# Kernel tuning notes

Hardware: AMD Instinct MI355X
Metric: run time of the kernel (lower is better)

The kernel has to match this reference:

```python
"""Two layers of a hybrid chunk-causal streaming encoder (parallel head groups: Mamba-2 SSD || chunked gMLP spatial gating, then a gated ConvFFN), run for two request groups that share the same weights.

Inputs:
  x_prompt       (BATCH, SEQ, D_MODEL)         first SEQ frames of BATCH new streams (positions 0..SEQ-1)
  x_sample       (DEC_BATCH, DEC_SEQ, D_MODEL) next DEC_SEQ frames of DEC_BATCH running streams (positions PAST_LEN..)
  state_ssd_conv (DEPTH, DEC_BATCH, SSD_CONV-1, D_XBC)  last 3 pre-conv x/B/C rows of the SSD short conv
  state_ssd      (DEPTH, DEC_BATCH, SSD_HEADS, SSD_HEAD_DIM, D_STATE)  SSD recurrent state
  state_ffn_conv (DEPTH, DEC_BATCH, FFN_CONV-1, 2*D_FF)  last 2 up-projected rows of the ConvFFN depthwise conv
  followed by the per-layer weights (leading DEPTH axis) and the final norm gain.
Outputs (tuple):
  y_prompt        (BATCH, SEQ, D_MODEL)
  y_sample        (DEC_BATCH, DEC_SEQ, D_MODEL)
  new_p_ssd_conv  (DEPTH, BATCH, SSD_CONV-1, D_XBC)
  new_p_ssd       (DEPTH, BATCH, SSD_HEADS, SSD_HEAD_DIM, D_STATE)
  new_p_ffn_conv  (DEPTH, BATCH, FFN_CONV-1, 2*D_FF)
  new_s_ssd_conv  (DEPTH, DEC_BATCH, SSD_CONV-1, D_XBC)
  new_s_ssd       (DEPTH, DEC_BATCH, SSD_HEADS, SSD_HEAD_DIM, D_STATE)
  new_s_ffn_conv  (DEPTH, DEC_BATCH, FFN_CONV-1, 2*D_FF)
  new_s_gmlp_v    (DEPTH, DEC_BATCH, DEC_SEQ, D_GMLP)  normalised v rows of the new (partial) 128-position gMLP chunk
"""
import jax, jax.numpy as jnp
from jax import lax
import numpy as np

D_MODEL = 2048
BATCH = 4
SEQ = 2048
DEPTH = 2
DEC_BATCH = 32
DEC_SEQ = 16

CHUNK = 64
D_MIX = 2 * D_MODEL
D_SSD = D_MIX // 2
SSD_HEAD_DIM = 64
SSD_HEADS = D_SSD // SSD_HEAD_DIM
SSD_GROUPS = 8
SSD_HEADS_PER_GROUP = SSD_HEADS // SSD_GROUPS
D_STATE = 128
SSD_CONV = 4
D_XBC = D_SSD + 2 * SSD_GROUPS * D_STATE
D_GMLP = D_MIX - D_SSD
GMLP_GROUPS = 8
GMLP_GROUP_DIM = D_GMLP // GMLP_GROUPS
GMLP_CHUNK = 128
D_IN = D_SSD + D_XBC + SSD_HEADS + 2 * D_GMLP
D_FF = 5632
FFN_CONV = 3
EPS = 1e-6


def _rmsnorm(x, w):
    xf = x.astype(jnp.float32)
    y = xf * lax.rsqrt(jnp.mean(xf * xf, axis=-1, keepdims=True) + EPS)
    return (y * w.astype(jnp.float32)).astype(x.dtype)


def _group_rmsnorm(x, w, groups):
    shp = x.shape
    xf = x.astype(jnp.float32).reshape(shp[:-1] + (groups, shp[-1] // groups))
    y = xf * lax.rsqrt(jnp.mean(xf * xf, axis=-1, keepdims=True) + EPS)
    return y.reshape(shp) * w.astype(jnp.float32)


def _causal_dwconv(x, buf, w, b):
    k = w.shape[0]
    L = x.shape[1]
    xp = jnp.concatenate([buf.astype(x.dtype), x], axis=1)
    y = xp[:, 0:L] * w[0] + b
    for i in range(1, k):
        y = y + xp[:, i:i + L] * w[i]
    return y, xp[:, L:]


def _ssd_scan(x, dt, a, bm, cm, h0, block):
    """Mamba-2 SSD, per-token recurrence h_t = exp(dt_t a) h_{t-1} + dt_t x_t B_t^T, y_t = h_t C_t,
    evaluated blockwise (quadratic within a block, state passed between blocks).
    x (b,L,H,P), dt (b,L,H), a (H,), bm/cm (b,L,G,N), h0 (b,H,P,N); all float32."""
    bsz, L = x.shape[0], x.shape[1]
    nc = L // block
    G, E, P, N = SSD_GROUPS, SSD_HEADS_PER_GROUP, SSD_HEAD_DIM, D_STATE
    xc = x.reshape(bsz, nc, block, G, E, P)
    dtc = dt.reshape(bsz, nc, block, G, E)
    bc = bm.reshape(bsz, nc, block, G, N)
    cc = cm.reshape(bsz, nc, block, G, N)
    acs = jnp.cumsum(dtc * a.reshape(G, E), axis=2)
    xdt = xc * dtc[..., None]
    causal = jnp.tril(jnp.ones((block, block), dtype=bool))
    seg = acs[:, :, :, None] - acs[:, :, None, :]
    decay = jnp.exp(jnp.where(causal[:, :, None, None], seg, -jnp.inf))
    cb = jnp.einsum('bcign,bcjgn->bcijg', cc, bc)
    y_diag = jnp.einsum('bcijge,bcjgep->bcigep', cb[..., None] * decay, xdt)
    decay_end = jnp.exp(acs[:, :, -1:] - acs)
    states = jnp.einsum('bcjgn,bcjgep->bcgepn', bc, xdt * decay_end[..., None])
    chunk_decay = jnp.exp(acs[:, :, -1])

    def step(h, inp):
        s, d = inp
        return d[..., None, None] * h + s, h

    h_final, h_prev = lax.scan(step, h0.reshape(bsz, G, E, P, N),
                               (jnp.moveaxis(states, 1, 0), jnp.moveaxis(chunk_decay, 1, 0)))
    h_prev = jnp.moveaxis(h_prev, 0, 1)
    y_off = jnp.einsum('bcign,bcgepn->bcigep', cc, h_prev) * jnp.exp(acs)[..., None]
    y = (y_diag + y_off).reshape(bsz, L, SSD_HEADS, P)
    return y, h_final.reshape(bsz, SSD_HEADS, P, N)


def _spatial_gate(u, v_n, w_s, b_s):
    bsz, L, _ = v_n.shape
    blk = min(GMLP_CHUNK, L)
    nc = L // blk
    vc = v_n.reshape(bsz, nc, blk, GMLP_GROUPS, GMLP_GROUP_DIM)
    pos = jnp.arange(blk)
    mask = (pos[None, :] // CHUNK) <= (pos[:, None] // CHUNK)
    w = jnp.where(mask[None], w_s[:, :blk, :blk], 0)
    s = jnp.einsum('gij,bcjgd->bcigd', w, vc) + b_s[:, :blk].T[None, None, :, :, None]
    return u * s.reshape(bsz, L, D_GMLP)


def _trunk_layer(x, conv_buf, h0, ffn_buf, norm1_w, w_in, ssd_conv_w, ssd_conv_b, dt_bias, a_log,
                 ssd_d, ssd_norm_w, gmlp_norm_w, gmlp_w_s, gmlp_b_s, w_out, norm2_w, w_up,
                 ffn_conv_w, ffn_conv_b, w_down):
    bsz, L, _ = x.shape
    f32 = jnp.float32
    h = _rmsnorm(x, norm1_w)
    proj = jnp.einsum('bld,de->ble', h, w_in)
    s1 = D_SSD
    s2 = s1 + D_XBC
    s3 = s2 + SSD_HEADS
    s4 = s3 + D_GMLP
    z, xbc, dt_raw, u, v = proj[..., :s1], proj[..., s1:s2], proj[..., s2:s3], proj[..., s3:s4], proj[..., s4:]
    xbc, new_conv = _causal_dwconv(xbc, conv_buf, ssd_conv_w, ssd_conv_b)
    xbc = jax.nn.silu(xbc).astype(f32)
    xs = xbc[..., :D_SSD].reshape(bsz, L, SSD_HEADS, SSD_HEAD_DIM)
    bm = xbc[..., D_SSD:D_SSD + SSD_GROUPS * D_STATE].reshape(bsz, L, SSD_GROUPS, D_STATE)
    cm = xbc[..., D_SSD + SSD_GROUPS * D_STATE:].reshape(bsz, L, SSD_GROUPS, D_STATE)
    dt = jax.nn.softplus(dt_raw.astype(f32) + dt_bias.astype(f32))
    a = -jnp.exp(a_log.astype(f32))
    y, h_new = _ssd_scan(xs, dt, a, bm, cm, h0.astype(f32), min(CHUNK, L))
    y = y + ssd_d.astype(f32)[:, None] * xs
    y = y.reshape(bsz, L, D_SSD) * jax.nn.silu(z.astype(f32))
    y_ssd = _group_rmsnorm(y, ssd_norm_w, SSD_GROUPS).astype(x.dtype)
    u = jax.nn.gelu(u)
    v_n = _group_rmsnorm(jax.nn.gelu(v), gmlp_norm_w, GMLP_GROUPS).astype(x.dtype)
    y_gmlp = _spatial_gate(u, v_n, gmlp_w_s, gmlp_b_s).astype(x.dtype)
    mix = jnp.concatenate([y_ssd, y_gmlp], axis=-1)
    x = x + jnp.einsum('ble,ed->bld', mix, w_out)
    h = _rmsnorm(x, norm2_w)
    up = jnp.einsum('bld,df->blf', h, w_up)
    up, new_ffn = _causal_dwconv(up, ffn_buf, ffn_conv_w, ffn_conv_b)
    g, val = up[..., :D_FF], up[..., D_FF:]
    x = x + jnp.einsum('blf,fd->bld', jax.nn.silu(g) * val, w_down)
    return x, new_conv, h_new, new_ffn, v_n


def setup_inputs(seed: int = 0) -> dict:
    key = jax.random.key(seed)
    ks = jax.random.split(key, 24)
    f32 = jnp.float32
    nrm = lambda k, shp, s: jax.random.normal(k, shp, f32) * s
    dt0 = jnp.exp(jax.random.uniform(ks[8], (DEPTH, SSD_HEADS), f32, np.log(1e-3), np.log(1e-1)))
    return {
        'x_prompt': nrm(ks[0], (BATCH, SEQ, D_MODEL), 1.0),
        'x_sample': nrm(ks[1], (DEC_BATCH, DEC_SEQ, D_MODEL), 1.0),
        'state_ssd_conv': nrm(ks[2], (DEPTH, DEC_BATCH, SSD_CONV - 1, D_XBC), 1.0),
        'state_ssd': nrm(ks[3], (DEPTH, DEC_BATCH, SSD_HEADS, SSD_HEAD_DIM, D_STATE), 0.1),
        'state_ffn_conv': nrm(ks[4], (DEPTH, DEC_BATCH, FFN_CONV - 1, 2 * D_FF), 1.0),
        'norm1_w': 1.0 + nrm(ks[5], (DEPTH, D_MODEL), 0.02),
        'w_in': nrm(ks[6], (DEPTH, D_MODEL, D_IN), D_MODEL ** -0.5),
        'ssd_conv_w': nrm(ks[7], (DEPTH, SSD_CONV, D_XBC), 0.5),
        'ssd_conv_b': nrm(ks[9], (DEPTH, D_XBC), 0.02),
        'dt_bias': dt0 + jnp.log(-jnp.expm1(-dt0)),
        'a_log': jnp.log(jax.random.uniform(ks[10], (DEPTH, SSD_HEADS), f32, 1.0, 16.0)),
        'ssd_d': 1.0 + nrm(ks[11], (DEPTH, SSD_HEADS), 0.1),
        'ssd_norm_w': 1.0 + nrm(ks[12], (DEPTH, D_SSD), 0.02),
        'gmlp_norm_w': 1.0 + nrm(ks[13], (DEPTH, D_GMLP), 0.02),
        'gmlp_w_s': nrm(ks[14], (DEPTH, GMLP_GROUPS, GMLP_CHUNK, GMLP_CHUNK), GMLP_CHUNK ** -0.5),
        'gmlp_b_s': 1.0 + nrm(ks[15], (DEPTH, GMLP_GROUPS, GMLP_CHUNK), 0.1),
        'w_out': nrm(ks[16], (DEPTH, D_MIX, D_MODEL), D_MIX ** -0.5),
        'norm2_w': 1.0 + nrm(ks[17], (DEPTH, D_MODEL), 0.02),
        'w_up': nrm(ks[18], (DEPTH, D_MODEL, 2 * D_FF), D_MODEL ** -0.5),
        'ffn_conv_w': nrm(ks[19], (DEPTH, FFN_CONV, 2 * D_FF), 0.6),
        'ffn_conv_b': nrm(ks[20], (DEPTH, 2 * D_FF), 0.02),
        'w_down': nrm(ks[21], (DEPTH, D_FF, D_MODEL), D_FF ** -0.5),
        'final_norm_w': 1.0 + nrm(ks[22], (D_MODEL,), 0.02),
    }


def reference(x_prompt, x_sample, state_ssd_conv, state_ssd, state_ffn_conv, norm1_w, w_in, ssd_conv_w,
              ssd_conv_b, dt_bias, a_log, ssd_d, ssd_norm_w, gmlp_norm_w, gmlp_w_s, gmlp_b_s, w_out,
              norm2_w, w_up, ffn_conv_w, ffn_conv_b, w_down, final_norm_w):
    bp = x_prompt.shape[0]
    yp, ys = x_prompt, x_sample
    p_conv, p_ssd, p_ffn = [], [], []
    s_conv, s_ssd, s_ffn, s_v = [], [], [], []
    for l in range(DEPTH):
        lw = (norm1_w[l], w_in[l], ssd_conv_w[l], ssd_conv_b[l], dt_bias[l], a_log[l], ssd_d[l],
              ssd_norm_w[l], gmlp_norm_w[l], gmlp_w_s[l], gmlp_b_s[l], w_out[l], norm2_w[l], w_up[l],
              ffn_conv_w[l], ffn_conv_b[l], w_down[l])
        yp, c, hs, f, _ = _trunk_layer(
            yp,
            jnp.zeros((bp, SSD_CONV - 1, D_XBC), yp.dtype),
            jnp.zeros((bp, SSD_HEADS, SSD_HEAD_DIM, D_STATE), jnp.float32),
            jnp.zeros((bp, FFN_CONV - 1, 2 * D_FF), yp.dtype),
            *lw)
        p_conv.append(c)
        p_ssd.append(hs)
        p_ffn.append(f)
        ys, c, hs, f, vn = _trunk_layer(ys, state_ssd_conv[l], state_ssd[l], state_ffn_conv[l], *lw)
        s_conv.append(c)
        s_ssd.append(hs)
        s_ffn.append(f)
        s_v.append(vn)
    yp = _rmsnorm(yp, final_norm_w)
    ys = _rmsnorm(ys, final_norm_w)
    return (yp, ys, jnp.stack(p_conv), jnp.stack(p_ssd), jnp.stack(p_ffn),
            jnp.stack(s_conv), jnp.stack(s_ssd), jnp.stack(s_ffn), jnp.stack(s_v))
```

## Files before the change

kernel.hip:

```cpp
#include <hip/hip_runtime.h>
#include <hip/hip_cooperative_groups.h>
#include <cstdio>
namespace cg = cooperative_groups;

#define LAS __attribute__((address_space(3)))
typedef unsigned short bf16_t;
typedef short bf16x8 __attribute__((ext_vector_type(8)));
typedef float f32x4 __attribute__((ext_vector_type(4)));
typedef unsigned u32x4 __attribute__((ext_vector_type(4)));
typedef unsigned u32x2 __attribute__((ext_vector_type(2)));

constexpr int TP = 8192, TS = 512, T = 8704;
constexpr int DM = 2048, NPROJ = 10240, NINP = 10496, DIN = 10272;
constexpr int DMIX = 4096, DFF = 5632, DUP = 11264;
constexpr float EPS = 1e-6f;
constexpr size_t WS_WIN = 0;
constexpr size_t WS_WOUT = WS_WIN + (size_t)NINP * DM * 2;
constexpr size_t WS_WUP = WS_WOUT + (size_t)DM * DMIX * 2;
constexpr size_t WS_WDN = WS_WUP + (size_t)DUP * DM * 2;
constexpr size_t WS_X = WS_WDN + (size_t)DM * DFF * 2;
constexpr size_t WS_H = WS_X + (size_t)T * DM * 4;
constexpr size_t WS_PROJ = WS_H + (size_t)T * DM * 2;
constexpr size_t WS_MIX = WS_PROJ + (size_t)T * DUP * 2;
constexpr size_t WS_DT = WS_MIX + (size_t)T * DFF * 2;
constexpr size_t WS_SSQ = WS_DT + (size_t)T * 32 * 4;
constexpr size_t WS_END = WS_SSQ + (size_t)T * 32 * 4;
constexpr size_t O_YP = 0, O_PCONV = 17825792, O_PSSD = 17924096, O_PFFN = 20021248, O_SCONV = 20201472, O_SSSD = 20987904, O_SFFN = 37765120, O_SV = 39206912;
constexpr int LDS_BYTES = 131072;

struct Params { const float* in[23]; float* out; unsigned char* ws; };
typedef const unsigned char __attribute__((address_space(4)))* kaptr_t;
#define KA_INIT kaptr_t ka_ = (kaptr_t)__builtin_amdgcn_kernarg_segment_ptr(); asm volatile("" : "+s"(ka_))
#define PIN(i) (*(const float* const __attribute__((address_space(4)))*)(ka_ + 8 * (i)))
#define POUT ((float*)PIN(23))
#define PWS ((unsigned char*)PIN(24))
#define TID_INIT int tid = threadIdx.x; asm volatile("" : "+v"(tid))
enum { I_XP = 0, I_XS, I_SCONV, I_SSSD, I_SFFN, I_N1W, I_WIN, I_CW, I_CB, I_DTB, I_ALOG, I_D, I_SNW, I_GNW, I_GWS, I_GBS, I_WOUT, I_N2W, I_WUP, I_FCW, I_FCB, I_WDN, I_FNW };

__device__ __forceinline__ float bf2f(bf16_t b) { return __uint_as_float(((unsigned)b) << 16); }
__device__ __forceinline__ unsigned pk2(float lo, float hi) { unsigned r; asm volatile("v_cvt_pk_bf16_f32 %0, %1, %2" : "=v"(r) : "v"(lo), "v"(hi)); return r; }
__device__ __forceinline__ bf16_t f2bf(float f) { return (bf16_t)(pk2(f, 0.f) & 0xffffu); }
__device__ __forceinline__ void unpack8(u32x4 v, float* f) {
#pragma unroll
    for (int i = 0; i < 4; ++i) { f[2 * i] = __uint_as_float(v[i] << 16); f[2 * i + 1] = __uint_as_float(v[i] & 0xffff0000u); }
}
__device__ __forceinline__ u32x4 pack8(const float* f) { u32x4 r; r.x = pk2(f[0], f[1]); r.y = pk2(f[2], f[3]); r.z = pk2(f[4], f[5]); r.w = pk2(f[6], f[7]); return r; }
__device__ __forceinline__ float silu_f(float x) { return x / (1.0f + __expf(-x)); }
__device__ __forceinline__ float gelu_f(float x) { const float t = 1.5957691216057308f * (x + 0.044715f * x * x * x); return x / (1.0f + __expf(-t)); }
__device__ __forceinline__ float softplus_f(float x) { return x > 20.f ? x : __logf(1.0f + __expf(x)); }
__device__ __forceinline__ float wave_sum(float v) {
#pragma unroll
    for (int o = 32; o > 0; o >>= 1) v += __shfl_xor(v, o);
    return v;
}

namespace pg8 {
constexpr int BM = 256, BK = 64, HALF = 128, HTB = HALF * BK * 2, NXCD = 8, WGM = 8;
__device__ __forceinline__ int lds_byte(int r, int c) { const int st = (r >> 4) * 2 + (c >> 5), rr = r & 15, cc = c & 31, ob = rr * 64 + cc * 2; return st * 1024 + (ob ^ (((ob >> 9) & 1) << 5)); }
__device__ __forceinline__ void stage_rc(int b, int& R, int& C) { const int st = b / 1024, sb = b % 1024, swz = sb ^ (((sb >> 9) & 1) << 5); R = (st >> 1) * 16 + swz / 64; C = (st & 1) * 32 + (swz % 64) / 2; }
__device__ __forceinline__ int perm32(int rho) { const int n = rho >> 4, i = rho & 15; return 8 * (i >> 2) + 4 * n + (i & 3); }
struct Unit { int pm, pn; };
struct Gemm { const bf16_t* A; const bf16_t* Bt; int M, N, K; };
struct StaticOrder {
    int nM, nN, nwg, G, c;
    __device__ void init(int M, int N, int G_, int c_) { nM = M / BM; nN = N / BM; nwg = nM * nN; G = G_; c = c_; }
    __device__ bool next(int i, Unit& u) const {
        const long L = (long)i * G + c; if (L >= nwg) return false;
        int wgid = (int)L; { const int q = nwg / NXCD, r = nwg % NXCD, xcd = wgid % NXCD, off = wgid / NXCD; wgid = (xcd < r ? xcd * (q + 1) : r * (q + 1) + (xcd - r) * q) + off; }
        const int nig = WGM * nN, gid = wgid / nig, fm = gid * WGM, gsz = (nM - fm) < WGM ? (nM - fm) : WGM;
        u.pm = fm + ((wgid % nig) % gsz); u.pn = (wgid % nig) / gsz; return true;
    }
};
template <class Epi>
__device__ __forceinline__ void gemm_phase(LAS unsigned char* lds, const Gemm g, const StaticOrder& S, const Epi& E) {
    int tid = threadIdx.x; asm volatile("" : "+v"(tid));
    const int wid = __builtin_amdgcn_readfirstlane(tid >> 6), lane = tid & 63, wr = wid >> 2, wc = wid & 3, fr = lane & 15, fq = lane >> 4;
    int K = __builtin_amdgcn_readfirstlane(g.K); asm volatile("" : "+s"(K));
    const int nt = K / BK;
    unsigned voffA[2], voffB[2];
#pragma unroll
    for (int i = 0; i < 2; ++i) { int R, C; stage_rc(tid * 16 + i * 8192, R, C); const int Rb = (R & ~31) + perm32(R & 31);
        voffA[i] = (unsigned)(R * K + C) * 2u; voffB[i] = (unsigned)(Rb * K + C) * 2u; }
    const size_t kstep = (size_t)(BK * 2);
    const size_t hstep = (size_t)HALF * K * 2;
    const size_t tstep = 2 * hstep;
    const unsigned ldsw = (unsigned)wid * 1024u;
    const int aoff = lds_byte(wr * 64 + fr, fq * 8), boff = lds_byte(wc * 32 + fr, fq * 8);
#define PG8_SA(b, h) (((b) * 2 + (h)) * HTB)
#define PG8_SB(b, h) ((4 + (b) * 2 + (h)) * HTB)
#define PG8_STAGE(bufoff, gbase, voff) do { _Pragma("unroll") for (int _i = 0; _i < 2; ++_i) \
        __builtin_amdgcn_global_load_lds((const unsigned*)((const char*)(gbase) + (voff)[_i]), (LAS unsigned*)(lds + (bufoff) + ldsw + _i * 8192), 16, 0, 0); } while (0)
#define PG8_LDA(dst, b, h) do { _Pragma("unroll") for (int m = 0; m < 4; ++m) _Pragma("unroll") for (int k = 0; k < 2; ++k) dst[m][k] = *(const LAS bf16x8*)(lds + PG8_SA(b, h) + aoff + m * 2048 + k * 1024); } while (0)
#define PG8_LDB(dst, b, h) do { _Pragma("unroll") for (int n = 0; n < 2; ++n) _Pragma("unroll") for (int k = 0; k < 2; ++k) dst[n][k] = *(const LAS bf16x8*)(lds + PG8_SB(b, h) + boff + n * 2048 + k * 1024); } while (0)
#define PG8_MMA(ai, bj, At, Bt) do { __builtin_amdgcn_s_setprio(1); _Pragma("unroll") for (int m = 0; m < 4; ++m) _Pragma("unroll") for (int n = 0; n < 2; ++n) _Pragma("unroll") for (int k = 0; k < 2; ++k) \
        acc[ai][bj][m][n] = __builtin_amdgcn_mfma_f32_16x16x32_bf16(Bt[n][k], At[m][k], acc[ai][bj][m][n], 0, 0, 0); __builtin_amdgcn_s_setprio(0); } while (0)
#define PG8_WAIT_V(n) asm volatile("s_waitcnt vmcnt(" #n ")" ::: "memory")
#define PG8_WAIT_L(n) asm volatile("s_waitcnt lgkmcnt(" #n ")" ::: "memory")
#define PG8_BAR __builtin_amdgcn_s_barrier()
#define PG8_SCHED __builtin_amdgcn_sched_barrier(0)
    Unit cur, nxt; int ui = 0;
    if (!S.next(0, cur)) return;
    f32x4 acc[2][2][4][2];
#pragma unroll
    for (int a = 0; a < 2; ++a)
#pragma unroll
        for (int b = 0; b < 2; ++b)
#pragma unroll
            for (int m = 0; m < 4; ++m)
#pragma unroll
                for (int n = 0; n < 2; ++n) acc[a][b][m][n] = (f32x4){0.f, 0.f, 0.f, 0.f};
    bf16x8 At[4][2], B0[2][2], B1[2][2];
    const char* cA = (const char*)g.A + (size_t)cur.pm * tstep; const char* cB = (const char*)g.Bt + (size_t)cur.pn * tstep;
    PG8_STAGE(PG8_SB(0, 0), cB, voffB); PG8_STAGE(PG8_SA(0, 0), cA, voffA); PG8_STAGE(PG8_SB(0, 1), cB + hstep, voffB); PG8_STAGE(PG8_SA(0, 1), cA + hstep, voffA);
    if (wr == 1) PG8_BAR;
    PG8_WAIT_V(4); PG8_BAR;
    PG8_STAGE(PG8_SB(1, 0), cB + kstep, voffB); PG8_STAGE(PG8_SA(1, 0), cA + kstep, voffA); PG8_STAGE(PG8_SB(1, 1), cB + hstep + kstep, voffB);
    PG8_WAIT_V(6); PG8_BAR;
    for (;;) {
        const bool has_next = S.next(ui + 1, nxt);
        const char* nA = has_next ? (const char*)g.A + (size_t)nxt.pm * tstep : cA; const char* nB = has_next ? (const char*)g.Bt + (size_t)nxt.pn * tstep : cB;
        for (int t = 0; t < nt; t += 2) {
            const bool last = (t == nt - 2);
            const char* a1 = cA + (size_t)(t + 1) * kstep;
            const char* a2 = last ? nA : cA + (size_t)(t + 2) * kstep; const char* b2 = last ? nB : cB + (size_t)(t + 2) * kstep;
            const char* a3 = a2 + kstep; const char* b3 = b2 + kstep;
            PG8_LDB(B0, 0, 0); PG8_SCHED; PG8_LDA(At, 0, 0); PG8_STAGE(PG8_SA(1, 1), a1 + hstep, voffA);
            PG8_WAIT_L(8); PG8_BAR; PG8_WAIT_L(0); PG8_MMA(0, 0, At, B0); PG8_BAR; PG8_SCHED;
            PG8_LDB(B1, 0, 1); PG8_STAGE(PG8_SB(0, 0), b2, voffB);
            PG8_BAR; PG8_WAIT_L(0); PG8_MMA(0, 1, At, B1); PG8_BAR;
            PG8_LDA(At, 0, 1); PG8_STAGE(PG8_SA(0, 0), a2, voffA);
            PG8_BAR; PG8_WAIT_L(0); PG8_MMA(1, 0, At, B0); PG8_BAR; PG8_SCHED;
            PG8_STAGE(PG8_SB(0, 1), b2 + hstep, voffB);
            PG8_WAIT_V(6); PG8_BAR; PG8_MMA(1, 1, At, B1); PG8_BAR;
            PG8_LDB(B0, 1, 0); PG8_SCHED; PG8_LDA(At, 1, 0); PG8_STAGE(PG8_SA(0, 1), a2 + hstep, voffA);
            PG8_WAIT_L(8); PG8_BAR; PG8_WAIT_L(0); PG8_MMA(0, 0, At, B0); PG8_BAR; PG8_SCHED;
            PG8_LDB(B1, 1, 1); PG8_STAGE(PG8_SB(1, 0), b3, voffB);
            PG8_BAR; PG8_WAIT_L(0); PG8_MMA(0, 1, At, B1); PG8_BAR;
            PG8_LDA(At, 1, 1); PG8_STAGE(PG8_SA(1, 0), a3, voffA);
            PG8_BAR; PG8_WAIT_L(0); PG8_MMA(1, 0, At, B0); PG8_BAR; PG8_SCHED;
            PG8_STAGE(PG8_SB(1, 1), b3 + hstep, voffB);
            PG8_WAIT_V(6); PG8_BAR; PG8_MMA(1, 1, At, B1); PG8_BAR;
        }
        E(acc, cur, wr, wc, fr, fq);
        if (!has_next) break;
#pragma unroll
        for (int a = 0; a < 2; ++a)
#pragma unroll
            for (int b = 0; b < 2; ++b)
#pragma unroll
                for (int m = 0; m < 4; ++m)
#pragma unroll
                    for (int n = 0; n < 2; ++n) acc[a][b][m][n] = (f32x4){0.f, 0.f, 0.f, 0.f};
        cur = nxt; cA = nA; cB = nB; ++ui;
    }
    PG8_WAIT_V(0);
    if (wr == 0) PG8_BAR;
    PG8_BAR;
#undef PG8_SA
#undef PG8_SB
#undef PG8_STAGE
#undef PG8_LDA
#undef PG8_LDB
#undef PG8_MMA
#undef PG8_WAIT_V
#undef PG8_WAIT_L
#undef PG8_BAR
#undef PG8_SCHED
}
}
using pg8::Unit;

struct EpiG1 {
    bf16_t* P; float* DT; const float* dtb;
    __device__ __forceinline__ void operator()(const f32x4 (&acc)[2][2][4][2], const Unit& u, int wr, int wc, int fr, int fq) const {
        const int row0 = u.pm * 256 + wr * 64 + fr;
        if (u.pn < 40) {
            const int mode = u.pn < 8 ? 1 : (u.pn < 24 ? 0 : 2);
            const int col0 = u.pn * 256 + wc * 32 + 8 * fq;
#pragma unroll
            for (int ai = 0; ai < 2; ++ai)
#pragma unroll
                for (int m = 0; m < 4; ++m) { bf16_t* rowp = P + (size_t)(row0 + ai * 128 + m * 16) * NPROJ + col0;
#pragma unroll
                    for (int bj = 0; bj < 2; ++bj) { float v[8];
#pragma unroll
                        for (int j = 0; j < 4; ++j) { v[j] = acc[ai][bj][m][0][j]; v[4 + j] = acc[ai][bj][m][1][j]; }
                        if (mode == 1) {
#pragma unroll
                            for (int j = 0; j < 8; ++j) v[j] = silu_f(v[j]); }
                        else if (mode == 2) {
#pragma unroll
                            for (int j = 0; j < 8; ++j) v[j] = gelu_f(v[j]); }
                        *(u32x4*)(rowp + bj * 128) = pack8(v); } }
        } else if (wc == 0) {
#pragma unroll
            for (int ai = 0; ai < 2; ++ai)
#pragma unroll
                for (int m = 0; m < 4; ++m) { float* rowp = DT + (size_t)(row0 + ai * 128 + m * 16) * 32 + 8 * fq;
#pragma unroll
                    for (int n = 0; n < 2; ++n) { f32x4 o;
#pragma unroll
                        for (int j = 0; j < 4; ++j) o[j] = softplus_f(acc[ai][0][m][n][j] + dtb[8 * fq + 4 * n + j]);
                        *(f32x4*)(rowp + 4 * n) = o; } }
        }
    }
};
struct EpiX {
    float* X;
    __device__ __forceinline__ void operator()(const f32x4 (&acc)[2][2][4][2], const Unit& u, int wr, int wc, int fr, int fq) const {
        const int row0 = u.pm * 256 + wr * 64 + fr, col0 = u.pn * 256 + wc * 32 + 8 * fq;
#pragma unroll
        for (int ai = 0; ai < 2; ++ai)
#pragma unroll
            for (int m = 0; m < 4; ++m) { float* rowp = X + (size_t)(row0 + ai * 128 + m * 16) * DM + col0;
#pragma unroll
                for (int bj = 0; bj < 2; ++bj) { f32x4* q = (f32x4*)(rowp + bj * 128); f32x4 a = q[0], b = q[1]; q[0] = a + acc[ai][bj][m][0]; q[1] = b + acc[ai][bj][m][1]; } }
    }
};
struct EpiUp {
    bf16_t* U;
    __device__ __forceinline__ void operator()(const f32x4 (&acc)[2][2][4][2], const Unit& u, int wr, int wc, int fr, int fq) const {
        const int row0 = u.pm * 256 + wr * 64 + fr, col0 = u.pn * 256 + wc * 32 + 8 * fq;
#pragma unroll
        for (int ai = 0; ai < 2; ++ai)
#pragma unroll
            for (int m = 0; m < 4; ++m) { bf16_t* rowp = U + (size_t)(row0 + ai * 128 + m * 16) * DUP + col0;
#pragma unroll
                for (int bj = 0; bj < 2; ++bj) { u32x4 w; w.x = pk2(acc[ai][bj][m][0][0], acc[ai][bj][m][0][1]); w.y = pk2(acc[ai][bj][m][0][2], acc[ai][bj][m][0][3]);
                    w.z = pk2(acc[ai][bj][m][1][0], acc[ai][bj][m][1][1]); w.w = pk2(acc[ai][bj][m][1][2], acc[ai][bj][m][1][3]); *(u32x4*)(rowp + bj * 128) = w; } }
    }
};

__device__ __forceinline__ int map_col(int n, int mode) {
    if (mode == 0) return n;
    if (n < 6144) return n; if (n < 10240) return n + 32; if (n < 10272) return n - 10240 + 6144; return -1;
}
__device__ __forceinline__ void convert_w(const float* __restrict__ src, int K, int Nsrc, bf16_t* __restrict__ dst, int Ndst, int mode, unsigned char* shm) {
    float* tile = (float*)shm;
    TID_INIT;
    const int ntn = Ndst / 64, ntk = K / 64, ntile = ntn * ntk;
    const int tkk = tid >> 4, tn4 = tid & 15, wn = tid >> 3, wk8 = tid & 7;
    for (int t = blockIdx.x; t < ntile; t += gridDim.x) {
        const int tn = t % ntn, tk = t / ntn, n0 = tn * 64, k0 = tk * 64;
        const int sc = map_col(n0 + 4 * tn4, mode);
#pragma unroll
        for (int i = 0; i < 2; ++i) { const int k = tkk + 32 * i; f32x4 v = (f32x4){0.f, 0.f, 0.f, 0.f};
            if (sc >= 0) v = *(const f32x4*)(src + (size_t)(k0 + k) * Nsrc + sc);
#pragma unroll
            for (int j = 0; j < 4; ++j) tile[k * 65 + 4 * tn4 + j] = v[j]; }
        __syncthreads();
        float f[8];
#pragma unroll
        for (int j = 0; j < 8; ++j) f[j] = tile[(8 * wk8 + j) * 65 + wn];
        *(u32x4*)(dst + (size_t)(n0 + wn) * K + k0 + 8 * wk8) = pack8(f);
        __syncthreads();
    }
}

template <int MODE>
__device__ __forceinline__ void phase_norm(const Params& p, const float* __restrict__ w) {
    KA_INIT; TID_INIT;
    const int lane = tid & 63, gw = blockIdx.x * 8 + (tid >> 6), nw = gridDim.x * 8;
    float* X = (float*)(PWS + WS_X); bf16_t* H = (bf16_t*)(PWS + WS_H);
    for (int row = gw; row < T; row += nw) {
        const float* src = MODE == 0 ? (row < TP ? PIN(I_XP) + (size_t)row * DM : PIN(I_XS) + (size_t)(row - TP) * DM) : X + (size_t)row * DM;
        f32x4 v[8]; float ss = 0.f;
#pragma unroll
        for (int i = 0; i < 8; ++i) { v[i] = *(const f32x4*)(src + i * 256 + lane * 4); ss += v[i][0] * v[i][0] + v[i][1] * v[i][1] + v[i][2] * v[i][2] + v[i][3] * v[i][3]; }
        ss = wave_sum(ss);
        const float rstd = rsqrtf(ss * (1.0f / DM) + EPS);
#pragma unroll
        for (int i = 0; i < 8; ++i) { const int c = i * 256 + lane * 4; const f32x4 wv = *(const f32x4*)(w + c);
            if (MODE == 0) *(f32x4*)(X + (size_t)row * DM + c) = v[i];
            f32x4 o = v[i] * rstd * wv;
            if (MODE == 2) *(f32x4*)(POUT + O_YP + (size_t)row * DM + c) = o;
            else { u32x2 pk; pk.x = pk2(o[0], o[1]); pk.y = pk2(o[2], o[3]); *(u32x2*)(H + (size_t)row * DM + c) = pk; } }
    }
}

__device__ __forceinline__ bf16x8 ldfrag(const bf16_t* base, int ld, int row0, int k0, int lane) { return *(const bf16x8*)(base + (row0 + (lane & 15)) * ld + k0 + (lane >> 4) * 8); }
__device__ __forceinline__ f32x4 mma16(bf16x8 x, bf16x8 y, f32x4 c) { return __builtin_amdgcn_mfma_f32_16x16x32_bf16(x, y, c, 0, 0, 0); }

__device__ __forceinline__ void ssd_chain(const Params& p, int l, bool sample, int seq, int hd, unsigned char* shm) {
    KA_INIT; TID_INIT;
    const int lane = tid & 63, w = tid >> 6, r = lane & 15, q = lane >> 4;
    bf16_t* Cs = (bf16_t*)(shm + 0);
    bf16_t* Bs = (bf16_t*)(shm + 17408);
    bf16_t* BT = (bf16_t*)(shm + 34816);
    bf16_t* XT = (bf16_t*)(shm + 53248);
    bf16_t* Ms = (bf16_t*)(shm + 62464);
    bf16_t* Hs = (bf16_t*)(shm + 71680);
    float* dts = (float*)(shm + 89088);
    float* acss = dts + 64; float* scs = acss + 64; float* part = scs + 64;
    const bf16_t* proj = (const bf16_t*)(PWS + WS_PROJ); const float* DT = (const float*)(PWS + WS_DT);
    bf16_t* mix = (bf16_t*)(PWS + WS_MIX); float* ssq = (float*)(PWS + WS_SSQ);
    const int g = hd >> 2, nchunk = sample ? 1 : 32, nvalid = sample ? 16 : 64;
    const int rowbase = sample ? TP + seq * 16 : seq * 2048;
    const float Dh = PIN(I_D)[l * 32 + hd];
    const float a_neg = -__expf(PIN(I_ALOG)[l * 32 + hd]);
    const float* cw = PIN(I_CW) + (size_t)l * 4 * 4096; const float* cb = PIN(I_CB) + (size_t)l * 4096;
    const int ib = w >> 1, pb0 = 2 * (w & 1), pbS = w >> 1, nb0 = 4 * (w & 1);
    f32x4 hacc[4];
    {
        const size_t hoff = ((size_t)((l * 32 + seq) * 32 + hd) * 64 + 16 * pbS + r) * 128;
#pragma unroll
        for (int tt = 0; tt < 4; ++tt) {
            f32x4 h = (f32x4){0.f, 0.f, 0.f, 0.f};
            if (sample) h = *(const f32x4*)(PIN(I_SSSD) + hoff + 16 * (nb0 + tt) + 4 * q);
            hacc[tt] = h;
            u32x2 pk; pk.x = pk2(h[0], h[1]); pk.y = pk2(h[2], h[3]);
            *(u32x2*)(Hs + (16 * pbS + r) * 136 + 16 * (nb0 + tt) + 4 * q) = pk;
        }
    }
    for (int c = 0; c < nchunk; ++c) {
        const int R0 = rowbase + c * 64;
        if (w < 5) {
            const int t = lane;
#pragma unroll 1
            for (int it = 0; it < 8; ++it) {
                const int cv = w * 8 + it;
                const int ch = cv < 8 ? hd * 64 + cv * 8 : (cv < 24 ? 2048 + g * 128 + (cv - 8) * 8 : 3072 + g * 128 + (cv - 24) * 8);
                float raw[4][8];
#pragma unroll
                for (int k = 0; k < 4; ++k) {
                    const int tt = t - 3 + k;
#pragma unroll
                    for (int j = 0; j < 8; ++j) raw[k][j] = 0.f;
                    if (tt >= 0) { if (tt < nvalid) unpack8(*(const u32x4*)(proj + (size_t)(R0 + tt) * NPROJ + 2048 + ch), raw[k]); }
                    else if (sample) { const float* sp = PIN(I_SCONV) + ((size_t)(l * 32 + seq) * 3 + (3 + tt)) * 4096 + ch; const f32x4 a = *(const f32x4*)sp, b = *(const f32x4*)(sp + 4);
// ... 186 lines not shown
    }
}

__device__ __forceinline__ void phase_e2(const Params& p, int l) {
    KA_INIT; TID_INIT;
    const bf16_t* up = (const bf16_t*)(PWS + WS_PROJ); bf16_t* act = (bf16_t*)(PWS + WS_MIX);
    const float* fw = PIN(I_FCW) + (size_t)l * 3 * DUP; const float* fb = PIN(I_FCB) + (size_t)l * DUP;
    const int nth = gridDim.x * 512;
    for (int idx = blockIdx.x * 512 + tid; idx < 544 * 704; idx += nth) {
        const int f8 = idx % 704, rb = idx / 704, r0 = rb * 16, ch = f8 * 8;
        const bool sample = r0 >= TP; const int s = (r0 - TP) >> 4;
        const bool seqstart = sample || ((r0 & 2047) == 0);
        const bool seqend = sample || ((r0 & 2047) == 2032);
        float wg[3][8], wl[3][8], bg[8], bl[8];
#pragma unroll
        for (int k = 0; k < 3; ++k)
#pragma unroll
            for (int j = 0; j < 8; ++j) { wg[k][j] = fw[k * DUP + ch + j]; wl[k][j] = fw[k * DUP + DFF + ch + j]; }
#pragma unroll
        for (int j = 0; j < 8; ++j) { bg[j] = fb[ch + j]; bl[j] = fb[DFF + ch + j]; }
        float pg[2][8], pl[2][8];
#pragma unroll
        for (int k = 0; k < 2; ++k) {
#pragma unroll
            for (int j = 0; j < 8; ++j) { pg[k][j] = 0.f; pl[k][j] = 0.f; }
            if (!seqstart) { unpack8(*(const u32x4*)(up + (size_t)(r0 - 2 + k) * DUP + ch), pg[k]); unpack8(*(const u32x4*)(up + (size_t)(r0 - 2 + k) * DUP + DFF + ch), pl[k]); }
            else if (sample) { const float* sp = PIN(I_SFFN) + ((size_t)(l * 32 + s) * 2 + k) * DUP + ch;
#pragma unroll
                for (int j = 0; j < 8; ++j) { pg[k][j] = sp[j]; pl[k][j] = sp[DFF + j]; } }
        }
#pragma unroll 1
        for (int rr = 0; rr < 16; ++rr) {
            float cg_[8], cl[8], o[8];
            unpack8(*(const u32x4*)(up + (size_t)(r0 + rr) * DUP + ch), cg_); unpack8(*(const u32x4*)(up + (size_t)(r0 + rr) * DUP + DFF + ch), cl);
#pragma unroll
            for (int j = 0; j < 8; ++j) {
                const float a = bg[j] + wg[0][j] * pg[0][j] + wg[1][j] * pg[1][j] + wg[2][j] * cg_[j];
                const float b = bl[j] + wl[0][j] * pl[0][j] + wl[1][j] * pl[1][j] + wl[2][j] * cl[j];
                o[j] = silu_f(a) * b;
                pg[0][j] = pg[1][j]; pg[1][j] = cg_[j]; pl[0][j] = pl[1][j]; pl[1][j] = cl[j];
            }
            *(u32x4*)(act + (size_t)(r0 + rr) * DFF + ch) = pack8(o);
            if (seqend && rr >= 14) {
                float* op = POUT + (sample ? O_SFFN + ((size_t)(l * 32 + s) * 2 + (rr - 14)) * DUP : O_PFFN + ((size_t)(l * 4 + (r0 >> 11)) * 2 + (rr - 14)) * DUP) + ch;
                *(f32x4*)op = (f32x4){cg_[0], cg_[1], cg_[2], cg_[3]}; *(f32x4*)(op + 4) = (f32x4){cg_[4], cg_[5], cg_[6], cg_[7]};
                *(f32x4*)(op + DFF) = (f32x4){cl[0], cl[1], cl[2], cl[3]}; *(f32x4*)(op + DFF + 4) = (f32x4){cl[4], cl[5], cl[6], cl[7]};
            }
        }
    }
}


__device__ __forceinline__ void run_g1(LAS unsigned char* lds, const bf16_t* A, const bf16_t* Bt, bf16_t* P, float* DT, const float* dtb) {
    pg8::StaticOrder S; S.init(T, NINP, gridDim.x, blockIdx.x); pg8::Gemm g{A, Bt, T, NINP, DM}; EpiG1 E{P, DT, dtb}; pg8::gemm_phase(lds, g, S, E); }
__device__ __forceinline__ void run_gx(LAS unsigned char* lds, const bf16_t* A, const bf16_t* Bt, float* X, int K) {
    pg8::StaticOrder S; S.init(T, DM, gridDim.x, blockIdx.x); pg8::Gemm g{A, Bt, T, DM, K}; EpiX E{X}; pg8::gemm_phase(lds, g, S, E); }
__device__ __forceinline__ void run_g3(LAS unsigned char* lds, const bf16_t* A, const bf16_t* Bt, bf16_t* U) {
    pg8::StaticOrder S; S.init(T, DUP, gridDim.x, blockIdx.x); pg8::Gemm g{A, Bt, T, DUP, DM}; EpiUp E{U}; pg8::gemm_phase(lds, g, S, E); }
#ifndef EN_PREP
#define EN_PREP 1
#endif
#ifndef EN_GEMM
#define EN_GEMM 15
#endif
#ifndef EN_SSD
#define EN_SSD 1
#endif
#ifndef EN_GMLP
#define EN_GMLP 1
#endif
#ifndef EN_SN
#define EN_SN 1
#endif
#ifndef EN_E2
#define EN_E2 1
#endif
#define WSP(T_, off) ((T_*)(PWS + (off)))
#define GSYNC cg::this_grid().sync()
__global__ void __launch_bounds__(512, 2) fwd_kernel(Params p) {
    extern __shared__ __attribute__((aligned(16))) unsigned char shm[];
    for (int l = 0; l < 2; ++l) {
#if EN_PREP
        { KA_INIT;
        convert_w(PIN(I_WIN) + (size_t)l * DM * DIN, DM, DIN, WSP(bf16_t, WS_WIN), NINP, 1, shm);
        convert_w(PIN(I_WOUT) + (size_t)l * DMIX * DM, DMIX, DM, WSP(bf16_t, WS_WOUT), DM, 0, shm);
        convert_w(PIN(I_WUP) + (size_t)l * DM * DUP, DM, DUP, WSP(bf16_t, WS_WUP), DUP, 0, shm);
        convert_w(PIN(I_WDN) + (size_t)l * DFF * DM, DFF, DM, WSP(bf16_t, WS_WDN), DM, 0, shm);
        if (l == 0) phase_norm<0>(p, PIN(I_N1W)); else phase_norm<1>(p, PIN(I_N1W) + DM); }
#endif
        GSYNC;
        if (EN_GEMM & 1) { KA_INIT; run_g1((LAS unsigned char*)shm, WSP(bf16_t, WS_H), WSP(bf16_t, WS_WIN), WSP(bf16_t, WS_PROJ), WSP(float, WS_DT), PIN(I_DTB) + l * 32); }
        GSYNC;
        {
            const int step = blockIdx.x < 128 ? (1 << 20) : (int)gridDim.x - 128;
            if (EN_SSD) for (int it = blockIdx.x; it < 1152; it += step) { const bool smp = it >= 128; ssd_chain(p, l, smp, smp ? (it - 128) >> 5 : it >> 5, it & 31, shm); }
            if (EN_GMLP) if (blockIdx.x >= 128) for (int it = blockIdx.x - 128; it < 544; it += step) { const bool smp = it >= 512; gmlp_item(p, l, smp, smp ? it - 512 : it, shm); }
        }
        GSYNC;
        if (EN_SN) phase_sn(p, l);
        GSYNC;
        if (EN_GEMM & 2) { KA_INIT; run_gx((LAS unsigned char*)shm, WSP(bf16_t, WS_MIX), WSP(bf16_t, WS_WOUT), WSP(float, WS_X), DMIX); }
        GSYNC;
        { KA_INIT; phase_norm<1>(p, PIN(I_N2W) + (size_t)l * DM); }
        GSYNC;
        if (EN_GEMM & 4) { KA_INIT; run_g3((LAS unsigned char*)shm, WSP(bf16_t, WS_H), WSP(bf16_t, WS_WUP), WSP(bf16_t, WS_PROJ)); }
        GSYNC;
        if (EN_E2) phase_e2(p, l);
        GSYNC;
        if (EN_GEMM & 8) { KA_INIT; run_gx((LAS unsigned char*)shm, WSP(bf16_t, WS_MIX), WSP(bf16_t, WS_WDN), WSP(float, WS_X), DFF); }
        GSYNC;
    }
    { KA_INIT; phase_norm<2>(p, PIN(I_FNW)); }
}

extern "C" void kernel_launch(void* const* d_in, const int* in_sizes, int n_in, void* d_out, int out_size, void* d_ws, size_t ws_size, hipStream_t stream) {
    static int grid = 0;
    if (grid == 0) {
        if (n_in != 23 || ws_size < WS_END) { fprintf(stderr, "kernel_launch: n_in %d ws %zu (need %zu)\n", n_in, ws_size, (size_t)WS_END); grid = -1; return; }
        int dev = 0, cus = 0, per_cu = 0;
        hipGetDevice(&dev); hipDeviceGetAttribute(&cus, hipDeviceAttributeMultiprocessorCount, dev);
        hipFuncSetAttribute((const void*)fwd_kernel, hipFuncAttributeMaxDynamicSharedMemorySize, LDS_BYTES);
        hipOccupancyMaxActiveBlocksPerMultiprocessor(&per_cu, (const void*)fwd_kernel, 512, LDS_BYTES);
        (void)hipGetLastError();
        if (per_cu < 1) per_cu = 1;
        grid = cus;
        if (grid < 129) { fprintf(stderr, "kernel_launch: needs > 128 CUs\n"); grid = -1; return; }
    }
    if (grid < 0) return;
    Params p{};
    for (int i = 0; i < 23; ++i) p.in[i] = (const float*)d_in[i];
    p.out = (float*)d_out; p.ws = (unsigned char*)d_ws;
    void* args[] = {&p};
    hipError_t e = hipLaunchCooperativeKernel((const void*)fwd_kernel, dim3(grid), dim3(512), args, LDS_BYTES, stream);
    if (e != hipSuccess) fprintf(stderr, "cooperative launch failed: %s (grid %d)\n", hipGetErrorString(e), grid);
}
```

Before: 5.127 ms.

## Split-K the sample-row tail tiles of residual GEMMs and add hierarchical XCD barrier

The two residual GEMMs (out-proj and down-proj) now give each workgroup one regular prompt tile, plus a split-K slab of the 512 sample rows spread over idle workgroups. The slab partials are written to workspace and summed into X inside the following norm phase. This targets the load-imbalance tail where 16 sample tiles ran on few CUs. The cooperative grid sync is also replaced, after the first use, by a custom two-level atomic barrier (per-XCD counters, then a top level), with a memset of the barrier area per launch and spin timeouts. The gain is better CU use and cheaper barriers, at the cost of extra partial-sum traffic and a riskier hand-written barrier.

Measured after the change: 4.503 ms. 12.2% less time.

```diff
diff --git a/kernel.hip b/kernel.hip
--- a/kernel.hip
+++ b/kernel.hip
@@ -26,7 +26,7 @@
 constexpr size_t WS_SSQ = WS_DT + (size_t)T * 32 * 4;
 constexpr size_t WS_END = WS_SSQ + (size_t)T * 32 * 4;
 constexpr size_t O_YP = 0, O_PCONV = 17825792, O_PSSD = 17924096, O_PFFN = 20021248, O_SCONV = 20201472, O_SSSD = 20987904, O_SFFN = 37765120, O_SV = 39206912;
-constexpr int LDS_BYTES = 131072;
+constexpr int LDS_BYTES = 131072 + 256;
 
 struct Params { const float* in[23]; float* out; unsigned char* ws; };
 typedef const unsigned char __attribute__((address_space(4)))* kaptr_t;
@@ -59,24 +59,32 @@
 __device__ __forceinline__ int lds_byte(int r, int c) { const int st = (r >> 4) * 2 + (c >> 5), rr = r & 15, cc = c & 31, ob = rr * 64 + cc * 2; return st * 1024 + (ob ^ (((ob >> 9) & 1) << 5)); }
 __device__ __forceinline__ void stage_rc(int b, int& R, int& C) { const int st = b / 1024, sb = b % 1024, swz = sb ^ (((sb >> 9) & 1) << 5); R = (st >> 1) * 16 + swz / 64; C = (st & 1) * 32 + (swz % 64) / 2; }
 __device__ __forceinline__ int perm32(int rho) { const int n = rho >> 4, i = rho & 15; return 8 * (i >> 2) + 4 * n + (i & 3); }
-struct Unit { int pm, pn; };
+struct Unit { int pm, pn, kt0, nkt, slab; };
 struct Gemm { const bf16_t* A; const bf16_t* Bt; int M, N, K; };
 struct StaticOrder {
-    int nM, nN, nwg, G, c;
-    __device__ void init(int M, int N, int G_, int c_) { nM = M / BM; nN = N / BM; nwg = nM * nN; G = G_; c = c_; }
+    int nM, nN, nwg, G, c, nkt;
+    __device__ void init(int M, int N, int G_, int c_) { nM = M / BM; nN = N / BM; nwg = nM * nN; G = G_; c = c_; nkt = 0; }
     __device__ bool next(int i, Unit& u) const {
         const long L = (long)i * G + c; if (L >= nwg) return false;
         int wgid = (int)L; { const int q = nwg / NXCD, r = nwg % NXCD, xcd = wgid % NXCD, off = wgid / NXCD; wgid = (xcd < r ? xcd * (q + 1) : r * (q + 1) + (xcd - r) * q) + off; }
         const int nig = WGM * nN, gid = wgid / nig, fm = gid * WGM, gsz = (nM - fm) < WGM ? (nM - fm) : WGM;
-        u.pm = fm + ((wgid % nig) % gsz); u.pn = (wgid % nig) / gsz; return true;
+        u.pm = fm + ((wgid % nig) % gsz); u.pn = (wgid % nig) / gsz; u.kt0 = 0; u.nkt = nkt; u.slab = -1; return true;
     }
 };
-template <class Epi>
-__device__ __forceinline__ void gemm_phase(LAS unsigned char* lds, const Gemm g, const StaticOrder& S, const Epi& E) {
+struct HybridOrder {
+    StaticOrder so; int ns, kper, c;
+    __device__ void init(int K, int ns_, int G_, int c_) { so.init(TP, DM, G_, c_); so.nkt = K / BK; ns = ns_; kper = K / BK / ns_; c = c_; }
+    __device__ bool next(int i, Unit& u) const {
+        if (i == 0) { if (so.next(0, u)) return true; i = 1; }
+        if (i == 1 && c < 16 * ns) { const int s = c % ns, tile = c / ns; u.pm = 32 + (tile >> 3); u.pn = tile & 7; u.kt0 = s * kper; u.nkt = kper; u.slab = (tile >> 3) * ns + s; return true; }
+        return false;
+    }
+};
+template <class Epi, class Sched>
+__device__ __forceinline__ void gemm_phase(LAS unsigned char* lds, const Gemm g, const Sched& S, const Epi& E) {
     int tid = threadIdx.x; asm volatile("" : "+v"(tid));
     const int wid = __builtin_amdgcn_readfirstlane(tid >> 6), lane = tid & 63, wr = wid >> 2, wc = wid & 3, fr = lane & 15, fq = lane >> 4;
     int K = __builtin_amdgcn_readfirstlane(g.K); asm volatile("" : "+s"(K));
-    const int nt = K / BK;
     unsigned voffA[2], voffB[2];
 #pragma unroll
     for (int i = 0; i < 2; ++i) { int R, C; stage_rc(tid * 16 + i * 8192, R, C); const int Rb = (R & ~31) + perm32(R & 31);
@@ -110,7 +118,7 @@
 #pragma unroll
                 for (int n = 0; n < 2; ++n) acc[a][b][m][n] = (f32x4){0.f, 0.f, 0.f, 0.f};
     bf16x8 At[4][2], B0[2][2], B1[2][2];
-    const char* cA = (const char*)g.A + (size_t)cur.pm * tstep; const char* cB = (const char*)g.Bt + (size_t)cur.pn * tstep;
+    const char* cA = (const char*)g.A + (size_t)cur.pm * tstep + (size_t)cur.kt0 * kstep; const char* cB = (const char*)g.Bt + (size_t)cur.pn * tstep + (size_t)cur.kt0 * kstep;
     PG8_STAGE(PG8_SB(0, 0), cB, voffB); PG8_STAGE(PG8_SA(0, 0), cA, voffA); PG8_STAGE(PG8_SB(0, 1), cB + hstep, voffB); PG8_STAGE(PG8_SA(0, 1), cA + hstep, voffA);
     if (wr == 1) PG8_BAR;
     PG8_WAIT_V(4); PG8_BAR;
@@ -118,7 +126,8 @@
     PG8_WAIT_V(6); PG8_BAR;
     for (;;) {
         const bool has_next = S.next(ui + 1, nxt);
-        const char* nA = has_next ? (const char*)g.A + (size_t)nxt.pm * tstep : cA; const char* nB = has_next ? (const char*)g.Bt + (size_t)nxt.pn * tstep : cB;
+        const char* nA = has_next ? (const char*)g.A + (size_t)nxt.pm * tstep + (size_t)nxt.kt0 * kstep : cA; const char* nB = has_next ? (const char*)g.Bt + (size_t)nxt.pn * tstep + (size_t)nxt.kt0 * kstep : cB;
+        const int nt = cur.nkt;
         for (int t = 0; t < nt; t += 2) {
             const bool last = (t == nt - 2);
             const char* a1 = cA + (size_t)(t + 1) * kstep;
@@ -206,15 +215,26 @@
     }
 };
 struct EpiX {
-    float* X;
+    float* X; float* SL;
     __device__ __forceinline__ void operator()(const f32x4 (&acc)[2][2][4][2], const Unit& u, int wr, int wc, int fr, int fq) const {
-        const int row0 = u.pm * 256 + wr * 64 + fr, col0 = u.pn * 256 + wc * 32 + 8 * fq;
-#pragma unroll
-        for (int ai = 0; ai < 2; ++ai)
-#pragma unroll
-            for (int m = 0; m < 4; ++m) { float* rowp = X + (size_t)(row0 + ai * 128 + m * 16) * DM + col0;
-#pragma unroll
-                for (int bj = 0; bj < 2; ++bj) { f32x4* q = (f32x4*)(rowp + bj * 128); f32x4 a = q[0], b = q[1]; q[0] = a + acc[ai][bj][m][0]; q[1] = b + acc[ai][bj][m][1]; } }
+        const int col0 = u.pn * 256 + wc * 32 + 8 * fq;
+        if (u.slab < 0) {
+            const int row0 = u.pm * 256 + wr * 64 + fr;
+#pragma unroll
+            for (int ai = 0; ai < 2; ++ai)
+#pragma unroll
+                for (int m = 0; m < 4; ++m) { float* rowp = X + (size_t)(row0 + ai * 128 + m * 16) * DM + col0;
+#pragma unroll
+                    for (int bj = 0; bj < 2; ++bj) { f32x4* q = (f32x4*)(rowp + bj * 128); f32x4 a = q[0], b = q[1]; q[0] = a + acc[ai][bj][m][0]; q[1] = b + acc[ai][bj][m][1]; } }
+        } else {
+            float* base = SL + (size_t)u.slab * 256 * DM; const int row0 = wr * 64 + fr;
+#pragma unroll
+            for (int ai = 0; ai < 2; ++ai)
+#pragma unroll
+                for (int m = 0; m < 4; ++m) { float* rowp = base + (size_t)(row0 + ai * 128 + m * 16) * DM + col0;
+#pragma unroll
+                    for (int bj = 0; bj < 2; ++bj) { f32x4* q = (f32x4*)(rowp + bj * 128); q[0] = acc[ai][bj][m][0]; q[1] = acc[ai][bj][m][1]; } }
+        }
     }
 };
 struct EpiUp {
@@ -258,11 +278,12 @@
 }
 
 template <int MODE>
-__device__ __forceinline__ void phase_norm(const Params& p, const float* __restrict__ w) {
+__device__ __forceinline__ void phase_norm(const Params& p, const float* __restrict__ w, int ns, unsigned char* shm) {
     KA_INIT; TID_INIT;
-    const int lane = tid & 63, gw = blockIdx.x * 8 + (tid >> 6), nw = gridDim.x * 8;
+    const int lane = tid & 63, wv_ = tid >> 6, gw = blockIdx.x * 8 + wv_, nw = gridDim.x * 8;
     float* X = (float*)(PWS + WS_X); bf16_t* H = (bf16_t*)(PWS + WS_H);
-    for (int row = gw; row < T; row += nw) {
+    const int nrows = ns > 0 ? TP : T;
+    for (int row = gw; row < nrows; row += nw) {
         const float* src = MODE == 0 ? (row < TP ? PIN(I_XP) + (size_t)row * DM : PIN(I_XS) + (size_t)(row - TP) * DM) : X + (size_t)row * DM;
         f32x4 v[8]; float ss = 0.f;
 #pragma unroll
@@ -275,6 +296,24 @@
             f32x4 o = v[i] * rstd * wv;
             if (MODE == 2) *(f32x4*)(POUT + O_YP + (size_t)row * DM + c) = o;
             else { u32x2 pk; pk.x = pk2(o[0], o[1]); pk.y = pk2(o[2], o[3]); *(u32x2*)(H + (size_t)row * DM + c) = pk; } }
+    }
+    if (ns > 0) {
+        float* red = (float*)shm; const float* SL = (const float*)(PWS + WS_PROJ);
+        for (int r = blockIdx.x; r < TS; r += gridDim.x) {
+            const int row = TP + r, pmi = r >> 8, rr = r & 255, c = wv_ * 256 + lane * 4;
+            f32x4 v = *(const f32x4*)(X + (size_t)row * DM + c);
+            for (int s = 0; s < ns; ++s) v += *(const f32x4*)(SL + ((size_t)(pmi * ns + s) * 256 + rr) * DM + c);
+            float ss = wave_sum(v[0] * v[0] + v[1] * v[1] + v[2] * v[2] + v[3] * v[3]);
+            if (lane == 0) red[wv_] = ss;
+            __syncthreads();
+            ss = red[0] + red[1] + red[2] + red[3] + red[4] + red[5] + red[6] + red[7];
+            const float rstd = rsqrtf(ss * (1.0f / DM) + EPS);
+            *(f32x4*)(X + (size_t)row * DM + c) = v;
+            const f32x4 o = v * rstd * *(const f32x4*)(w + c);
+            if (MODE == 2) *(f32x4*)(POUT + O_YP + (size_t)row * DM + c) = o;
+            else { u32x2 pk; pk.x = pk2(o[0], o[1]); pk.y = pk2(o[2], o[3]); *(u32x2*)(H + (size_t)row * DM + c) = pk; }
+            __syncthreads();
+        }
     }
 }
 
@@ -567,11 +606,11 @@
 
 
 __device__ __forceinline__ void run_g1(LAS unsigned char* lds, const bf16_t* A, const bf16_t* Bt, bf16_t* P, float* DT, const float* dtb) {
-    pg8::StaticOrder S; S.init(T, NINP, gridDim.x, blockIdx.x); pg8::Gemm g{A, Bt, T, NINP, DM}; EpiG1 E{P, DT, dtb}; pg8::gemm_phase(lds, g, S, E); }
-__device__ __forceinline__ void run_gx(LAS unsigned char* lds, const bf16_t* A, const bf16_t* Bt, float* X, int K) {
-    pg8::StaticOrder S; S.init(T, DM, gridDim.x, blockIdx.x); pg8::Gemm g{A, Bt, T, DM, K}; EpiX E{X}; pg8::gemm_phase(lds, g, S, E); }
+    pg8::StaticOrder S; S.init(T, NINP, gridDim.x, blockIdx.x); S.nkt = DM / 64; pg8::Gemm g{A, Bt, T, NINP, DM}; EpiG1 E{P, DT, dtb}; pg8::gemm_phase(lds, g, S, E); }
+__device__ __forceinline__ void run_gx(LAS unsigned char* lds, const bf16_t* A, const bf16_t* Bt, float* X, float* SL, int K, int ns) {
+    pg8::HybridOrder S; S.init(K, ns, gridDim.x, blockIdx.x); pg8::Gemm g{A, Bt, T, DM, K}; EpiX E{X, SL}; pg8::gemm_phase(lds, g, S, E); }
 __device__ __forceinline__ void run_g3(LAS unsigned char* lds, const bf16_t* A, const bf16_t* Bt, bf16_t* U) {
-    pg8::StaticOrder S; S.init(T, DUP, gridDim.x, blockIdx.x); pg8::Gemm g{A, Bt, T, DUP, DM}; EpiUp E{U}; pg8::gemm_phase(lds, g, S, E); }
+    pg8::StaticOrder S; S.init(T, DUP, gridDim.x, blockIdx.x); S.nkt = DM / 64; pg8::Gemm g{A, Bt, T, DUP, DM}; EpiUp E{U}; pg8::gemm_phase(lds, g, S, E); }
 #ifndef EN_PREP
 #define EN_PREP 1
 #endif
@@ -591,9 +630,69 @@
 #define EN_E2 1
 #endif
 #define WSP(T_, off) ((T_*)(PWS + (off)))
-#define GSYNC cg::this_grid().sync()
+constexpr size_t WS_BAR = WS_END;
+constexpr size_t WS_BAR_BYTES = 16384;
+constexpr size_t WS_TOTAL = WS_END + WS_BAR_BYTES;
+#define XB_TMO      128
+#define XB_XCNT(j)  (256  + 64 * (j))
+#define XB_XSUB(j)  (1280 + 64 * (j))
+#define XB_XGEN(j)  (2304 + 64 * (j))
+#define XB_TOP      3328
+#define XB_TOPGEN   3392
+#define XB_SPIN_CAP (1u << 18)
+__device__ __forceinline__ unsigned xb_ld(unsigned* p)              { return __hip_atomic_load(p, __ATOMIC_RELAXED, __HIP_MEMORY_SCOPE_AGENT); }
+__device__ __forceinline__ unsigned xb_add(unsigned* p, unsigned v) { return __hip_atomic_fetch_add(p, v, __ATOMIC_RELAXED, __HIP_MEMORY_SCOPE_AGENT); }
+__device__ __forceinline__ unsigned xb_xcc_id() { return (unsigned)__builtin_amdgcn_s_getreg((3 << 11) | 20) & 0xFu; }
+#define XB_SPIN(cond, bar) do { unsigned _sp = 0; while (cond) { __builtin_amdgcn_s_sleep(1); \
+    if ((++_sp & 255u) == 0u) { if (xb_ld(&(bar)[XB_TMO])) break; if (_sp > XB_SPIN_CAP) { atomicAdd(&(bar)[XB_TMO], 1u); break; } } } } while (0)
+__device__ __forceinline__ void xcd_barrier_complete(unsigned* bar, unsigned x, unsigned& nloc, unsigned& nx) {
+    const unsigned G = gridDim.x;
+    unsigned sum, cnt, mine, sp = 0u;
+    for (;;) {
+        sum = 0u; cnt = 0u; mine = 0u;
+#pragma unroll
+        for (unsigned j = 0; j < 16; ++j) { const unsigned c = xb_ld(&bar[XB_XCNT(j)]); sum += c; cnt += (c > 0u) ? 1u : 0u; mine = (j == x) ? c : mine; }
+        if (sum == G) break;
+        __builtin_amdgcn_s_sleep(1);
+        if ((++sp & 255u) == 0u) { if (xb_ld(&bar[XB_TMO])) break; if (sp > XB_SPIN_CAP) { atomicAdd(&bar[XB_TMO], 1u); break; } }
+    }
+    nloc = mine > 0u ? mine : 1u; nx = cnt > 0u ? cnt : 1u;
+}
+__device__ __forceinline__ void xcd_barrier(unsigned* bar, volatile LAS unsigned* st) {
+    asm volatile("s_waitcnt vmcnt(0)" ::: "memory");
+    __syncthreads();
+    if (threadIdx.x == 0) {
+        const unsigned x = xb_xcc_id();
+        __builtin_amdgcn_s_waitcnt(0);
+        unsigned nloc = st[0], nx = st[1];
+        if (nloc == 0u) { xcd_barrier_complete(bar, x, nloc, nx); st[0] = nloc; st[1] = nx; }
+        const unsigned old = xb_add(&bar[XB_XSUB(x)], 1u);
+        const unsigned gen = old / nloc;
+        if (old + 1u == (gen + 1u) * nloc) {
+            __builtin_amdgcn_fence(__ATOMIC_RELEASE, "agent");
+            asm volatile("s_waitcnt vmcnt(0)" ::: "memory");
+            const unsigned og = xb_add(&bar[XB_TOP], 1u);
+            const unsigned tg = og / nx;
+            if (og + 1u == (tg + 1u) * nx) xb_add(&bar[XB_TOPGEN], 1u);
+            else XB_SPIN(xb_ld(&bar[XB_TOPGEN]) == tg, bar);
+            __builtin_amdgcn_fence(__ATOMIC_ACQUIRE, "agent");
+            xb_add(&bar[XB_XGEN(x)], 1u);
+            asm volatile("s_waitcnt vmcnt(0)" ::: "memory");
+        } else {
+            XB_SPIN(xb_ld(&bar[XB_XGEN(x)]) == gen, bar);
+            __builtin_amdgcn_fence(__ATOMIC_ACQUIRE, "agent");
+            asm volatile("s_waitcnt vmcnt(0)" ::: "memory");
+        }
+    }
+    __syncthreads();
+}
+#define GSYNC do { KA_INIT; xcd_barrier((unsigned*)(PWS + WS_BAR), (volatile LAS unsigned*)((LAS unsigned char*)shm + 131072)); } while (0)
 __global__ void __launch_bounds__(512, 2) fwd_kernel(Params p) {
     extern __shared__ __attribute__((aligned(16))) unsigned char shm[];
+    { KA_INIT;
+      volatile LAS unsigned* st = (volatile LAS unsigned*)((LAS unsigned char*)shm + 131072);
+      if (threadIdx.x == 0) { st[0] = 0u; st[1] = 0u; (void)xb_add(&((unsigned*)(PWS + WS_BAR))[XB_XCNT(xb_xcc_id())], 1u); }
+      __syncthreads(); }
     for (int l = 0; l < 2; ++l) {
 #if EN_PREP
         { KA_INIT;
@@ -601,9 +700,9 @@
         convert_w(PIN(I_WOUT) + (size_t)l * DMIX * DM, DMIX, DM, WSP(bf16_t, WS_WOUT), DM, 0, shm);
         convert_w(PIN(I_WUP) + (size_t)l * DM * DUP, DM, DUP, WSP(bf16_t, WS_WUP), DUP, 0, shm);
         convert_w(PIN(I_WDN) + (size_t)l * DFF * DM, DFF, DM, WSP(bf16_t, WS_WDN), DM, 0, shm);
-        if (l == 0) phase_norm<0>(p, PIN(I_N1W)); else phase_norm<1>(p, PIN(I_N1W) + DM); }
+        if (l == 0) phase_norm<0>(p, PIN(I_N1W), 0, shm); else phase_norm<1>(p, PIN(I_N1W) + DM, 11, shm); }
 #endif
-        GSYNC;
+        if (l == 0) cg::this_grid().sync(); else GSYNC;
         if (EN_GEMM & 1) { KA_INIT; run_g1((LAS unsigned char*)shm, WSP(bf16_t, WS_H), WSP(bf16_t, WS_WIN), WSP(bf16_t, WS_PROJ), WSP(float, WS_DT), PIN(I_DTB) + l * 32); }
         GSYNC;
         {
@@ -614,24 +713,24 @@
         GSYNC;
         if (EN_SN) phase_sn(p, l);
         GSYNC;
-        if (EN_GEMM & 2) { KA_INIT; run_gx((LAS unsigned char*)shm, WSP(bf16_t, WS_MIX), WSP(bf16_t, WS_WOUT), WSP(float, WS_X), DMIX); }
+        if (EN_GEMM & 2) { KA_INIT; run_gx((LAS unsigned char*)shm, WSP(bf16_t, WS_MIX), WSP(bf16_t, WS_WOUT), WSP(float, WS_X), WSP(float, WS_PROJ), DMIX, 16); }
         GSYNC;
-        { KA_INIT; phase_norm<1>(p, PIN(I_N2W) + (size_t)l * DM); }
+        { KA_INIT; phase_norm<1>(p, PIN(I_N2W) + (size_t)l * DM, 16, shm); }
         GSYNC;
         if (EN_GEMM & 4) { KA_INIT; run_g3((LAS unsigned char*)shm, WSP(bf16_t, WS_H), WSP(bf16_t, WS_WUP), WSP(bf16_t, WS_PROJ)); }
         GSYNC;
         if (EN_E2) phase_e2(p, l);
         GSYNC;
-        if (EN_GEMM & 8) { KA_INIT; run_gx((LAS unsigned char*)shm, WSP(bf16_t, WS_MIX), WSP(bf16_t, WS_WDN), WSP(float, WS_X), DFF); }
+        if (EN_GEMM & 8) { KA_INIT; run_gx((LAS unsigned char*)shm, WSP(bf16_t, WS_MIX), WSP(bf16_t, WS_WDN), WSP(float, WS_X), WSP(float, WS_PROJ), DFF, 11); }
         GSYNC;
     }
-    { KA_INIT; phase_norm<2>(p, PIN(I_FNW)); }
+    { KA_INIT; phase_norm<2>(p, PIN(I_FNW), 11, shm); }
 }
 
 extern "C" void kernel_launch(void* const* d_in, const int* in_sizes, int n_in, void* d_out, int out_size, void* d_ws, size_t ws_size, hipStream_t stream) {
     static int grid = 0;
     if (grid == 0) {
-        if (n_in != 23 || ws_size < WS_END) { fprintf(stderr, "kernel_launch: n_in %d ws %zu (need %zu)\n", n_in, ws_size, (size_t)WS_END); grid = -1; return; }
+        if (n_in != 23 || ws_size < WS_TOTAL) { fprintf(stderr, "kernel_launch: n_in %d ws %zu (need %zu)\n", n_in, ws_size, (size_t)WS_TOTAL); grid = -1; return; }
         int dev = 0, cus = 0, per_cu = 0;
         hipGetDevice(&dev); hipDeviceGetAttribute(&cus, hipDeviceAttributeMultiprocessorCount, dev);
         hipFuncSetAttribute((const void*)fwd_kernel, hipFuncAttributeMaxDynamicSharedMemorySize, LDS_BYTES);
@@ -642,6 +741,7 @@
         if (grid < 129) { fprintf(stderr, "kernel_launch: needs > 128 CUs\n"); grid = -1; return; }
     }
     if (grid < 0) return;
+    (void)hipMemsetAsync((unsigned char*)d_ws + WS_BAR, 0, WS_BAR_BYTES, stream);
     Params p{};
     for (int i = 0; i < 23; ++i) p.in[i] = (const float*)d_in[i];
     p.out = (float*)d_out; p.ws = (unsigned char*)d_ws;
```
